# Kernel optimization log

Hardware: AMD Instinct MI355X
Metric: run time of the kernel (lower is better)

The kernel has to match this reference:

```python
"""Hybrid bidirectional encoder block (1 layer) with parallel gated token mixers and a PEER channel mixer.

Per layer l:
  h    = RMSNorm(x)
  proj = h @ W_in            single combined projection, columns partitioned into
                             [HGRN2 q | HGRN2 i | HGRN2 f_fwd | HGRN2 f_bwd | HGRN2 out-gate |
                              conv B | conv C | conv h | memory-attn q | 3 merge gates]
  A: bidirectional HGRN2 (4 heads, state 128x128, chunkwise), group RMSNorm, swish output gate
  B: short gated conv  y = B * conv3(C * h), centred depthwise width-3
  M: 4-head cross-attention into 256 memory tokens (mem)
  each branch projected to D_MODEL, merged with per-channel sigmoid gates, one output projection
  x    = x + W_out(sum_n sigmoid(g_n) * W_n(branch_n))
  x    = x + PEER(RMSNorm(x))   8 heads, product keys 128x128 -> 16384 single-neuron experts
  y    = RMSNorm_final(x)
Inputs: x (BATCH, SEQ, D_MODEL), mem (BATCH, 256, D_MODEL), per-layer weights.
Output: (BATCH, SEQ, D_MODEL).
"""
import jax, jax.numpy as jnp
from jax import lax

D_MODEL = 1024
BATCH = 16
SEQ = 2048
DEPTH = 1

EPS = 1e-6
N_MEM = 256
BRANCH_WIDTH = 512
N_BRANCH = 3
HG_HEADS = 4
HG_DK = 128
HG_DV = 128
HG_WIDTH = HG_HEADS * HG_DV
HG_CHUNK = 64
SC_WIDTH = BRANCH_WIDTH
SC_KERNEL = 3
MX_HEADS = 4
MX_HD = 128
MX_WIDTH = MX_HEADS * MX_HD
IN_SPLITS = tuple(BRANCH_WIDTH * i for i in range(1, 10))
IN_COLS = 9 * BRANCH_WIDTH + N_BRANCH * D_MODEL
PEER_HEADS = 8
PEER_NKEYS = 128
PEER_N = PEER_NKEYS * PEER_NKEYS
PEER_DQ = 256
PEER_TOPK = 16
PEER_TOKEN_BLOCK = 128


def rms_norm(x, g):
    xf = x.astype(jnp.float32)
    y = xf * lax.rsqrt(jnp.mean(xf * xf, axis=-1, keepdims=True) + EPS)
    return (y * g.astype(jnp.float32)).astype(x.dtype)


def hgrn2_chunk_scan(q, k, v, log_f):
    """Forward-direction HGRN2 recurrence in chunkwise form (float32).
    S_t = diag(f_t) S_{t-1} + k_t v_t^T,  o_t = S_t^T q_t.
    q, k, log_f: (B, S, H, DK); v: (B, S, H, DV) -> (B, S, H, DV)."""
    B, S, H, _ = q.shape
    C = HG_CHUNK
    n = S // C
    to_chunks = lambda t: t.reshape(B, n, C, H, t.shape[-1]).transpose(0, 3, 1, 2, 4)
    q, k, v, log_f = map(to_chunks, (q, k, v, log_f))
    G = jnp.cumsum(log_f, axis=3)
    G_ref = G[:, :, :, C // 2 - 1:C // 2, :]
    q_r = q * jnp.exp(G - G_ref)
    k_r = k * jnp.exp(G_ref - G)
    scores = jnp.einsum('bhncd,bhnsd->bhncs', q_r, k_r)
    mask = jnp.tril(jnp.ones((C, C), dtype=bool))
    intra = jnp.einsum('bhncs,bhnse->bhnce', jnp.where(mask, scores, 0.0), v)
    G_last = G[:, :, :, -1:, :]
    dS = jnp.einsum('bhncd,bhnce->bhnde', k * jnp.exp(G_last - G), v)
    decay = jnp.exp(G_last[:, :, :, 0, :])

    def step(S_prev, inp):
        dS_c, dec_c = inp
        return dec_c[..., None] * S_prev + dS_c, S_prev

    S0 = jnp.zeros((B, H, q.shape[-1], v.shape[-1]), jnp.float32)
    _, S_start = lax.scan(step, S0, (jnp.moveaxis(dS, 2, 0), jnp.moveaxis(decay, 2, 0)))
    S_start = jnp.moveaxis(S_start, 0, 2)
    inter = jnp.einsum('bhncd,bhnde->bhnce', q * jnp.exp(G), S_start)
    o = intra + inter
    return o.transpose(0, 2, 3, 1, 4).reshape(B, S, H, v.shape[-1])


def hgrn2_direction(q, v, z, lb, reverse):
    """One scan direction with its own forget-gate logits z and lower bound lb."""
    B, S = z.shape[:2]
    zf = z.astype(jnp.float32)
    log_f = jnp.log(lb + (1.0 - lb) * jax.nn.sigmoid(zf))
    k = (1.0 - lb) * jax.nn.sigmoid(-zf)
    heads = lambda t: t.reshape(B, S, HG_HEADS, HG_DK)
    args = (heads(q), heads(k), v.reshape(B, S, HG_HEADS, HG_DV), heads(log_f))
    if reverse:
        args = tuple(jnp.flip(t, axis=1) for t in args)
    o = hgrn2_chunk_scan(*args)
    return jnp.flip(o, axis=1) if reverse else o


def token_mixers(h, mem, w_in, lb, hg_norm_g, sc_conv_w, mem_norm_g, w_mem_kv, w_branch, w_out):
    B, S, _ = h.shape
    proj = h @ w_in
    hq, hi, hf_fwd, hf_bwd, hg, sb, sc, sh, mq, gates = jnp.split(proj, IN_SPLITS, axis=-1)

    q = jax.nn.silu(hq.astype(jnp.float32))
    v = hi.astype(jnp.float32)
    o = hgrn2_direction(q, v, hf_fwd, lb[0], False) + hgrn2_direction(q, v, hf_bwd, lb[1], True)
    o = o * lax.rsqrt(jnp.mean(o * o, axis=-1, keepdims=True) + EPS)
    y_hg = (o.reshape(B, S, HG_WIDTH) * hg_norm_g.astype(jnp.float32)
            * jax.nn.silu(hg.astype(jnp.float32))).astype(h.dtype)

    u = sc * sh
    conv = lax.conv_general_dilated(u, sc_conv_w[:, None, :], window_strides=(1,), padding='SAME',
                                    dimension_numbers=('NWC', 'WIO', 'NWC'),
                                    feature_group_count=SC_WIDTH)
    y_sc = sb * conv

    m = rms_norm(mem, mem_norm_g)
    mk, mv = jnp.split(m @ w_mem_kv, 2, axis=-1)
    qh = mq.reshape(B, S, MX_HEADS, MX_HD)
    kh = mk.reshape(B, N_MEM, MX_HEADS, MX_HD)
    vh = mv.reshape(B, N_MEM, MX_HEADS, MX_HD)
    logits = jnp.einsum('bshd,bmhd->bhsm', qh, kh).astype(jnp.float32) * (MX_HD ** -0.5)
    p = jax.nn.softmax(logits, axis=-1).astype(h.dtype)
    y_mx = jnp.einsum('bhsm,bmhd->bshd', p, vh).reshape(B, S, MX_WIDTH)

    branches = jnp.stack([y_hg, y_sc, y_mx], axis=2)
    projected = jnp.einsum('bsnc,ncd->bsnd', branches, w_branch)
    gate = jax.nn.sigmoid(gates.reshape(B, S, N_BRANCH, D_MODEL))
    merged = jnp.sum(gate * projected, axis=2)
    return merged @ w_out


def peer(h, w_q, sub_keys, u, v):
    """Product-key retrieval over PEER_N single-neuron experts."""
    B, S, D = h.shape
    T = B * S
    hf = h.reshape(T, D)
    q = (hf @ w_q).reshape(T, PEER_HEADS, 2, PEER_DQ // 2).astype(jnp.float32)
    s = jnp.einsum('thpd,hpkd->thpk', q, sub_keys.astype(jnp.float32))
    top_s, top_i = lax.top_k(s, PEER_TOPK)
    cand_s = (top_s[:, :, 0, :, None] + top_s[:, :, 1, None, :]).reshape(T, PEER_HEADS, -1)
    cand_i = (top_i[:, :, 0, :, None] * PEER_NKEYS + top_i[:, :, 1, None, :]).reshape(T, PEER_HEADS, -1)
    best_s, best_pos = lax.top_k(cand_s, PEER_TOPK)
    expert_idx = jnp.take_along_axis(cand_i, best_pos, axis=-1)
    gate = jax.nn.softmax(best_s, axis=-1).astype(h.dtype)

    nb = T // PEER_TOKEN_BLOCK

    def block(args):
        xb, idxb, gb = args
        ub = jnp.take(u, idxb, axis=0)
        act = jax.nn.gelu(jnp.einsum('td,thkd->thk', xb, ub), approximate=False)
        vb = jnp.take(v, idxb, axis=0)
        return jnp.einsum('thk,thkd->td', gb * act, vb)

    out = lax.map(block, (hf.reshape(nb, PEER_TOKEN_BLOCK, D),
                          expert_idx.reshape(nb, PEER_TOKEN_BLOCK, PEER_HEADS, PEER_TOPK),
                          gate.reshape(nb, PEER_TOKEN_BLOCK, PEER_HEADS, PEER_TOPK)))
    return out.reshape(B, S, D)


def setup_inputs(seed: int = 0) -> dict:
    key = jax.random.key(seed)
    ks = jax.random.split(key, 20)
    f32 = jnp.float32
    nrm = lambda k, shape, scale: jax.random.normal(k, shape, f32) * scale
    gain = lambda k, shape: 1.0 + 0.05 * jax.random.normal(k, shape, f32)
    return {
        "x": nrm(ks[0], (BATCH, SEQ, D_MODEL), 1.0),
        "mem": nrm(ks[1], (BATCH, N_MEM, D_MODEL), 1.0),
        "norm_mix_g": gain(ks[2], (DEPTH, D_MODEL)),
        "w_in": nrm(ks[3], (DEPTH, D_MODEL, IN_COLS), D_MODEL ** -0.5),
        "hg_lb": nrm(ks[4], (DEPTH + 1, 2, HG_WIDTH), 0.1),
        "hg_norm_g": gain(ks[5], (DEPTH, HG_WIDTH)),
        "sc_conv_w": nrm(ks[6], (DEPTH, SC_KERNEL, SC_WIDTH), SC_KERNEL ** -0.5),
        "mem_norm_g": gain(ks[7], (DEPTH, D_MODEL)),
        "w_mem_kv": nrm(ks[8], (DEPTH, D_MODEL, 2 * MX_WIDTH), D_MODEL ** -0.5),
        "w_branch": nrm(ks[9], (DEPTH, N_BRANCH, BRANCH_WIDTH, D_MODEL), BRANCH_WIDTH ** -0.5),
        "w_out": nrm(ks[10], (DEPTH, D_MODEL, D_MODEL), D_MODEL ** -0.5),
        "norm_ffn_g": gain(ks[11], (DEPTH, D_MODEL)),
        "peer_w_q": nrm(ks[12], (DEPTH, D_MODEL, PEER_HEADS * PEER_DQ), D_MODEL ** -0.5),
        "peer_sub_keys": nrm(ks[13], (DEPTH, PEER_HEADS, 2, PEER_NKEYS, PEER_DQ // 2), (PEER_DQ // 2) ** -0.5),
        "peer_u": nrm(ks[14], (DEPTH, PEER_N, D_MODEL), D_MODEL ** -0.5),
        "peer_v": nrm(ks[15], (DEPTH, PEER_N, D_MODEL), D_MODEL ** -0.5),
        "final_norm_g": gain(ks[16], (D_MODEL,)),
    }


def reference(x, mem, norm_mix_g, w_in, hg_lb, hg_norm_g, sc_conv_w, mem_norm_g, w_mem_kv,
              w_branch, w_out, norm_ffn_g, peer_w_q, peer_sub_keys, peer_u, peer_v, final_norm_g):
    lb_table = jnp.cumsum(jax.nn.softmax(hg_lb.astype(jnp.float32), axis=0), axis=0)
    for l in range(DEPTH):
        h = rms_norm(x, norm_mix_g[l])
        x = x + token_mixers(h, mem, w_in[l], lb_table[l], hg_norm_g[l], sc_conv_w[l],
                             mem_norm_g[l], w_mem_kv[l], w_branch[l], w_out[l])
        h = rms_norm(x, norm_ffn_g[l])
        x = x + peer(h, peer_w_q[l], peer_sub_keys[l], peer_u[l], peer_v[l])
    return rms_norm(x, final_norm_g)
```

## Files before the change

### kernel.hip

```cpp
#include <hip/hip_runtime.h>
#include <cstdio>
#include <cstdint>

#ifndef MK_N_LAUNCHES
#define MK_N_LAUNCHES 1
#endif

#define LAS __attribute__((address_space(3)))
#define GAS __attribute__((address_space(1)))
typedef unsigned short bf16;
typedef short bf16x8 __attribute__((ext_vector_type(8)));
typedef short s16x4 __attribute__((ext_vector_type(4)));
typedef short v4i16_t __attribute__((ext_vector_type(4)));
typedef float f32x2 __attribute__((ext_vector_type(2)));
typedef float f32x4 __attribute__((ext_vector_type(4)));
typedef float f32x16 __attribute__((ext_vector_type(16)));
typedef unsigned u32x2 __attribute__((ext_vector_type(2)));
typedef unsigned u32x4 __attribute__((ext_vector_type(4)));
typedef __bf16 bf16x2_t __attribute__((ext_vector_type(2)));
typedef GAS unsigned gu32;
#define RLX_AGENT __ATOMIC_RELAXED, __HIP_MEMORY_SCOPE_AGENT
#define DI __device__ __forceinline__

constexpr int D_MODEL = 1024, BATCH = 16, SEQ = 2048, T_ALL = BATCH * SEQ;
// ... 689 lines not shown
#pragma unroll
        for (int ks = 0; ks < 8; ++ks) { const bf16x8 a = *(const LAS bf16x8*)(lds + K_OFF + (32 * kt + r) * KS + (16 * ks + 8 * hh) * 2); X = MFMA32(a, qf[ks], X); }
        float tm = X[0];
#pragma unroll
        for (int i = 1; i < 16; ++i) tm = fmaxf(tm, X[i]);
        tm *= scale;
        const float mn = fmaxf(m_run, tm); float ls = 0.f;
#pragma unroll
        for (int i = 0; i < 16; ++i) ls += __expf(X[i] * scale - mn);
        l_run = l_run * __expf(m_run - mn) + ls; m_run = mn;
    }
    { const float mo = __shfl_xor(m_run, 32), lo = __shfl_xor(l_run, 32); const float m = fmaxf(m_run, mo);
      l_run = l_run * __expf(m_run - m) + lo * __expf(mo - m); m_run = m; }
    const float inv_l = 1.0f / l_run;
    f32x16 O[4];
#pragma unroll
    for (int e = 0; e < 4; ++e)
#pragma unroll
        for (int i = 0; i < 16; ++i) O[e][i] = 0.f;
#pragma unroll 1
    for (int kt = 0; kt < 8; ++kt) {
        f32x16 X;
#pragma unroll
        for (int i = 0; i < 16; ++i) X[i] = 0.f;
#pragma unroll
        for (int ks = 0; ks < 8; ++ks) { const bf16x8 a = *(const LAS bf16x8*)(lds + K_OFF + (32 * kt + r) * KS + (16 * ks + 8 * hh) * 2); X = MFMA32(a, qf[ks], X); }
#pragma unroll
        for (int i = 0; i < 16; ++i) X[i] = __expf(X[i] * scale - m_run) * inv_l;
#pragma unroll
        for (int s2 = 0; s2 < 2; ++s2) { const bf16x8 xs = pack8(X, s2);
#pragma unroll
            for (int e = 0; e < 4; ++e) { const LAS unsigned char* vp = lds + V_OFF + (32 * e + r) * VS + (32 * kt + 16 * s2 + 4 * hh) * 2;
                const bf16x8 pb = cat8(*(const LAS s16x4*)vp, *(const LAS s16x4*)(vp + 16));
                O[e] = MFMA32(xs, pb, O[e]); } }
    }
    bf16* ymx = (bf16*)(F.ws + WS_YMX);
#pragma unroll
    for (int e = 0; e < 4; ++e)
#pragma unroll
        for (int i = 0; i < 16; ++i) ymx[(qrow0 + crow(i, hh)) * 512 + h * 128 + 32 * e + r] = (bf16)f2bf(O[e][i]);
    __syncthreads();
}

DI void conv_phase(Frame& F) {
    F.refresh();
    const bf16* proj = (const bf16*)(F.ws + WS_PROJ); bf16* ysc = (bf16*)(F.ws + WS_YSC); const float* cw = F.sc_conv_w;
    const int gt = F.vcu * 512 + F.tid, NGT = F.G * 512;
    for (int id = gt; id < TG * 64; id += NGT) {
        const int c8 = id & 63, t = id >> 6, ts = t & (SEQ - 1);
        const bf16* pr = proj + (size_t)t * PC + c8 * 8;
        const u32x4 z4 = (u32x4){0u, 0u, 0u, 0u};
        const u32x4 sb = *(const u32x4*)(pr + C_SB), c1 = *(const u32x4*)(pr + C_SC), h1 = *(const u32x4*)(pr + C_SH);
        const u32x4 c0 = ts > 0 ? *(const u32x4*)(pr - PC + C_SC) : z4, h0 = ts > 0 ? *(const u32x4*)(pr - PC + C_SH) : z4;
        const u32x4 c2 = ts < SEQ - 1 ? *(const u32x4*)(pr + PC + C_SC) : z4, h2 = ts < SEQ - 1 ? *(const u32x4*)(pr + PC + C_SH) : z4;
        const f32x4 wa0 = *(const f32x4*)(cw + c8 * 8), wa1 = *(const f32x4*)(cw + c8 * 8 + 4), wb0 = *(const f32x4*)(cw + 512 + c8 * 8), wb1 = *(const f32x4*)(cw + 512 + c8 * 8 + 4),
                    wc0 = *(const f32x4*)(cw + 1024 + c8 * 8), wc1 = *(const f32x4*)(cw + 1024 + c8 * 8 + 4);
        float y[8];
#pragma unroll
        for (int k = 0; k < 4; ++k) {
            const float w0l = k < 2 ? wa0[2 * k] : wa1[2 * k - 4], w0h = k < 2 ? wa0[2 * k + 1] : wa1[2 * k - 3];
            const float w1l = k < 2 ? wb0[2 * k] : wb1[2 * k - 4], w1h = k < 2 ? wb0[2 * k + 1] : wb1[2 * k - 3];
            const float w2l = k < 2 ? wc0[2 * k] : wc1[2 * k - 4], w2h = k < 2 ? wc0[2 * k + 1] : wc1[2 * k - 3];
            y[2 * k]     = bflo(sb[k]) * (w0l * (bflo(c0[k]) * bflo(h0[k])) + w1l * (bflo(c1[k]) * bflo(h1[k])) + w2l * (bflo(c2[k]) * bflo(h2[k])));
            y[2 * k + 1] = bfhi(sb[k]) * (w0h * (bfhi(c0[k]) * bfhi(h0[k])) + w1h * (bfhi(c1[k]) * bfhi(h1[k])) + w2h * (bfhi(c2[k]) * bfhi(h2[k]))); }
        u32x4 o; o.x = cvtpk(y[0], y[1]); o.y = cvtpk(y[2], y[3]); o.z = cvtpk(y[4], y[5]); o.w = cvtpk(y[6], y[7]);
        *(u32x4*)(ysc + (size_t)t * 512 + c8 * 8) = o;
    }
}

DI unsigned ord_key(float v, int idx) { unsigned u = __builtin_bit_cast(unsigned, v); u ^= (u >> 31) ? 0xFFFFFFFFu : 0x80000000u; return (u & 0xFFFFFF80u) | (unsigned)(127 - idx); }
DI float key_val(unsigned k) { unsigned u = k & 0xFFFFFF80u; u = (u & 0x80000000u) ? (u ^ 0x80000000u) : ~u; return __builtin_bit_cast(float, u); }
DI float dot2bf(unsigned a, unsigned b, float c) { return __builtin_amdgcn_fdot2_f32_bf16(__builtin_bit_cast(bf16x2_t, a), __builtin_bit_cast(bf16x2_t, b), c, false); }
DI float dot8(const u32x4& a, const u32x4& b, float c) { c = dot2bf(a.x, b.x, c); c = dot2bf(a.y, b.y, c); c = dot2bf(a.z, b.z, c); return dot2bf(a.w, b.w, c); }
__host__ __device__ constexpr int cand_off(int i) { return i == 0 ? 0 : i == 1 ? 16 : i == 2 ? 24 : i == 3 ? 29 : i == 4 ? 33 : i == 5 ? 36 : i == 6 ? 38 : i == 7 ? 40 : 34 + i; }
__host__ __device__ constexpr int cand_i(int c) { return c < 16 ? 0 : c < 24 ? 1 : c < 29 ? 2 : c < 33 ? 3 : c < 36 ? 4 : c < 38 ? 5 : c < 40 ? 6 : c < 42 ? 7 : c - 34; }
__host__ __device__ constexpr int cand_pos(int c) { return cand_i(c) * 16 + (c - cand_off(cand_i(c))); }

#define PEER_CE(i, j) do { const unsigned hi_ = max(k[i], k[j]), lo_ = min(k[i], k[j]); k[i] = hi_; k[j] = lo_; } while (0)
DI void peer_topk_first(const float* srow, LAS float* ssc, LAS int* six, int lane) {
    const int gq = lane >> 4, li = lane & 15;
    const float* sl = srow + (gq >> 1) * 256 + (gq & 1) * 128 + li * 8;
    f32x4 nva = *(const f32x4*)sl, nvb = *(const f32x4*)(sl + 4);
#pragma unroll 1
    for (int hp = 0; hp < 4; ++hp) {
        const f32x4 va = nva, vb = nvb;
        if (hp < 3) { nva = *(const f32x4*)(sl + 512 * (hp + 1)); nvb = *(const f32x4*)(sl + 512 * (hp + 1) + 4); }
        unsigned k[8];
        k[0] = ord_key(va.x, li * 8 + 0); k[1] = ord_key(va.y, li * 8 + 1); k[2] = ord_key(va.z, li * 8 + 2); k[3] = ord_key(va.w, li * 8 + 3);
        k[4] = ord_key(vb.x, li * 8 + 4); k[5] = ord_key(vb.y, li * 8 + 5); k[6] = ord_key(vb.z, li * 8 + 6); k[7] = ord_key(vb.w, li * 8 + 7);
        PEER_CE(0, 1); PEER_CE(2, 3); PEER_CE(4, 5); PEER_CE(6, 7); PEER_CE(0, 2); PEER_CE(1, 3); PEER_CE(4, 6); PEER_CE(5, 7); PEER_CE(1, 2); PEER_CE(5, 6);
        PEER_CE(0, 4); PEER_CE(1, 5); PEER_CE(2, 6); PEER_CE(3, 7); PEER_CE(2, 4); PEER_CE(3, 5); PEER_CE(1, 2); PEER_CE(3, 4); PEER_CE(5, 6);
        unsigned mine = 0u;
#pragma unroll
        for (int rd = 0; rd < 16; ++rd) {
            const unsigned m = row_max16(k[0]);
            mine = (li == rd) ? m : mine;
            const bool wn = (k[0] == m);
            k[0] = wn ? k[1] : k[0]; k[1] = wn ? k[2] : k[1]; k[2] = wn ? k[3] : k[2]; k[3] = wn ? k[4] : k[3];
            k[4] = wn ? k[5] : k[4]; k[5] = wn ? k[6] : k[5]; k[6] = wn ? k[7] : k[6]; k[7] = wn ? 0u : k[7];
        }
        const int o = ((2 * hp + (gq >> 1)) * 2 + (gq & 1)) * 16 + li;
        ssc[o] = key_val(mine); six[o] = 127 - (int)(mine & 127u);
    }
}
DI void peer_topk_second(const LAS float* ssc, const LAS int* six, LAS int* widx, LAS float* wgate, int lane, int emask) {
    const int ci = cand_i(lane), cj = lane - cand_off(ci); const bool cvalid = lane < 50;
    const int a16 = (lane ^ 16) << 2, a32 = (lane ^ 32) << 2;
#pragma unroll 2
    for (int hd = 0; hd < 8; ++hd) {
        const float a = ssc[(hd * 2) * 16 + ci], bq = ssc[(hd * 2 + 1) * 16 + cj];
        const int ia = six[(hd * 2) * 16 + ci], ib = six[(hd * 2 + 1) * 16 + cj];
        const float cs = a + bq;
        unsigned ck = __builtin_bit_cast(unsigned, cs); ck ^= (ck >> 31) ? 0xFFFFFFFFu : 0x80000000u; ck = cvalid ? ((ck & ~63u) | (unsigned)(63 - lane)) : 0u;
        int rank = 0;
#pragma unroll
        for (int c2 = 0; c2 < 50; ++c2) { const unsigned k2 = (unsigned)__builtin_amdgcn_readlane((int)ck, c2); rank += (int)(k2 > ck); }
        const bool sel = cvalid && rank < 16;
        const float mx = __builtin_bit_cast(float, __builtin_amdgcn_readlane(__builtin_bit_cast(int, cs), 0));
        const float ev = sel ? __builtin_amdgcn_exp2f((cs - mx) * 1.4426950408889634f) : 0.f;
        float sum = row_sum16(ev); sum += bperm_f(a16, sum); sum += bperm_f(a32, sum);
        if (sel) { widx[hd * 16 + rank] = ((ia * 128 + ib) & emask) * 512  ; wgate[hd * 16 + rank] = ev * __builtin_amdgcn_rcpf(sum); }
    }
}
#undef PEER_CE

constexpr float PEER_QSTEP = 0.35f;
constexpr float PEER_U_SCALE = 32.0f / PEER_QSTEP;
constexpr float PEER_UF4_SCALE = 64.0f;
constexpr float PEER_H4_SCALE = 2.0f;
#ifndef PROBE_SKIP
#define PROBE_SKIP 0
#endif
#define PSKIP(b) ((PROBE_SKIP >> (b)) & 1 && dry)
#ifndef PROBE_NODMA
#define PROBE_NODMA 0
#endif
#ifndef PROBE_EMASK
#define PROBE_EMASK 16383
#endif
#ifndef PEER_VARIANT
#define PEER_VARIANT 0
#endif
#ifndef PEER_R
#define PEER_R 16
#endif
#if PEER_R == 32
#define PEER_RM4 28
#elif PEER_R == 16
#define PEER_RM4 12
#elif PEER_R == 64
#define PEER_RM4 60
#endif
constexpr int PEER_NPROD = 2, PEER_NCONS = 8 - PEER_NPROD, PEER_CPP = PEER_NCONS / PEER_NPROD;
constexpr int PEER_SLOT_BYTES = 2048;
constexpr int PEER_FLAG_OFF = PEER_NCONS * 2 * PEER_SLOT_BYTES, PEER_PRIV_OFF = PEER_FLAG_OFF + 64, PEER_PRIV_BYTES = 2560, PEER_RING_OFF = 40960;
static_assert(PEER_PRIV_OFF + PEER_NCONS * PEER_PRIV_BYTES <= PEER_RING_OFF && PEER_RING_OFF + PEER_NCONS * PEER_R * 1024 <= MISC_OFF && PEER_R <= 64 && (PEER_R & (PEER_R - 1)) == 0 && PEER_NCONS % PEER_NPROD == 0, "PEER LDS map");
DI void glds16(const void* gsrc, unsigned lds_dst) { unsigned keep;
    asm volatile("s_mov_b32 %0, m0\n\ts_mov_b32 m0, %2\n\ts_nop 0\n\tglobal_load_lds_dwordx4 %1, off\n\ts_mov_b32 m0, %0" : "=&s"(keep) : "v"(gsrc), "s"(lds_dst) : "memory"); }
DI void glds16s(const void* sbase, unsigned voff, unsigned lds_dst) { unsigned keep;
    asm volatile("s_mov_b32 %0, m0\n\ts_mov_b32 m0, %3\n\ts_nop 0\n\tglobal_load_lds_dwordx4 %1, %2\n\ts_mov_b32 m0, %0" : "=&s"(keep) : "v"(voff), "s"(sbase), "s"(lds_dst) : "memory"); }
DI void glds16s_x4(const void* sbase, unsigned v0, unsigned v1, unsigned v2, unsigned v3, unsigned lds_dst) { unsigned keep;
    asm volatile("s_mov_b32 %0, m0\n\ts_mov_b32 m0, %6\n\ts_nop 0\n\tglobal_load_lds_dwordx4 %1, %5\n\tglobal_load_lds_dwordx4 %2, %5 offset:1024\n\tglobal_load_lds_dwordx4 %3, %5 offset:2048\n\tglobal_load_lds_dwordx4 %4, %5 offset:3072\n\ts_mov_b32 m0, %0"
                 : "=&s"(keep) : "v"(v0), "v"(v1), "v"(v2), "v"(v3), "s"(sbase), "s"(lds_dst) : "memory"); }
#define PEER_STR2(x) #x
#define PEER_STR(x) PEER_STR2(x)
typedef int i32x4 __attribute__((ext_vector_type(4)));
typedef int i32x8 __attribute__((ext_vector_type(8)));
DI void peer_phase(Frame& F, int tg, bool dry) {
    F.refresh();
    __syncthreads();
    const int lane = F.lane, wv = F.wave;
    volatile LAS unsigned* flags = (volatile LAS unsigned*)(F.lds + PEER_FLAG_OFF);
    if (F.tid < 2 * PEER_NCONS) flags[F.tid] = 0u;
    __syncthreads();
    const int NPG = F.G * PEER_NPROD;
    if (wv < PEER_NPROD) {
        const int pg = F.vcu * PEER_NPROD + wv;
        int i = 0;
        for (int tl = pg; tl < TG; tl += NPG, ++i) {
            float tch0 = 0.f;
            if (tl + NPG < TG) tch0 = ((const float*)(F.ws + WS_S) + (size_t)(tl + NPG) * 2048)[lane * 32];
            const int cidx = wv * PEER_CPP + (i % PEER_CPP), slot = (i / PEER_CPP) & 1;
            LAS float* ssc = (LAS float*)(F.lds + (cidx * 2 + slot) * PEER_SLOT_BYTES); LAS int* six = (LAS int*)(F.lds + (cidx * 2 + slot) * PEER_SLOT_BYTES + 1024);
            while (flags[cidx * 2 + slot] != 0u) __builtin_amdgcn_s_sleep(2);
            asm volatile("" ::: "memory");
            if (!PSKIP(0)) peer_topk_first((const float*)(F.ws + WS_S) + (size_t)tl * 2048, ssc, six, lane);
            asm volatile("s_waitcnt lgkmcnt(0)" :: "v"(tch0) : "memory");
            if (lane == 0) flags[cidx * 2 + slot] = 1u;
        }
    } else {
        const unsigned char* Ub = F.ws + WS_U; const unsigned char* Vb = F.ws + WS_V; const unsigned lo16 = 16u * (unsigned)(lane & 31);
        const int a16 = (lane ^ 16) << 2, a32 = (lane ^ 32) << 2; const int grp = lane >> 4;
        const int cidx = wv - PEER_NPROD, myprod = cidx / PEER_CPP, myr = cidx % PEER_CPP;
        LAS int* sidx = (LAS int*)(F.lds + PEER_PRIV_OFF + cidx * PEER_PRIV_BYTES); LAS float* sgate = (LAS float*)(F.lds + PEER_PRIV_OFF + cidx * PEER_PRIV_BYTES + 512);
        LAS unsigned char* ring = F.lds + PEER_RING_OFF + cidx * (PEER_R * 1024);
        const unsigned ringb = (unsigned)(uintptr_t)ring;
        LAS unsigned char* hrow = F.lds + PEER_PRIV_OFF + cidx * PEER_PRIV_BYTES + 1536;
        unsigned usw[4];
#pragma unroll
        for (int q = 0; q < 4; ++q) usw[q] = 16u * (unsigned)((lane & 31) ^ (2 * q + (lane >> 5))) + (4096u - 1024u * q);
        const LAS unsigned char* uadr[4];
#pragma unroll
        for (int j = 0; j < 4; ++j) uadr[j] = ring + (lane & 15) * 512 + 64 * (j ^ ((lane & 15) >> 2)) + 16 * (grp ^ (lane & 3));
        const int pg = F.vcu * PEER_NPROD + myprod, TSTEP = NPG * PEER_CPP;
        int kslot = 0;
        for (int tl = pg + myr * NPG; tl < TG; tl += TSTEP, ++kslot) {
            const size_t t = (size_t)tg * TG + tl;
            float tch1 = 0.f, tch2 = 0.f, tch3 = 0.f;
            if (tl + TSTEP < TG) { const size_t tn = t + TSTEP; tch1 = (F.out + tn * 1024)[(lane & 31) * 32];
                tch2 = ((const float*)((const bf16*)(F.ws + WS_XG) + tn * 1024))[(lane & 15) * 32]; tch3 = ((const float*)(F.ws + WS_SSP) + tn * 16)[lane & 15]; }
            const f32x4* sp = (const f32x4*)((const float*)(F.ws + WS_SSP) + t * 16);
            const f32x4 s0 = sp[0], s1 = sp[1], s2 = sp[2], s3 = sp[3];
            const float ssx = ((s0[0] + s0[1]) + (s0[2] + s0[3])) + ((s1[0] + s1[1]) + (s1[2] + s1[3])) + ((s2[0] + s2[1]) + (s2[2] + s2[3])) + ((s3[0] + s3[1]) + (s3[2] + s3[3]));
            const float hs = __builtin_amdgcn_rsqf(ssx * (1.0f / 1024.0f) + EPS) * PEER_H4_SCALE;
            { const bf16* xr = (const bf16*)(F.ws + WS_XG) + t * 1024 + 16 * lane; const u32x4 w0 = *(const u32x4*)xr, w1 = *(const u32x4*)(xr + 8);
              u32x2 hq;
              hq.x = __builtin_amdgcn_cvt_scalef32_pk_fp4_f32(0u, bflo(w0[0]) * hs, bfhi(w0[0]) * hs, 1.0f, 0); hq.x = __builtin_amdgcn_cvt_scalef32_pk_fp4_f32(hq.x, bflo(w0[1]) * hs, bfhi(w0[1]) * hs, 1.0f, 1);
              hq.x = __builtin_amdgcn_cvt_scalef32_pk_fp4_f32(hq.x, bflo(w0[2]) * hs, bfhi(w0[2]) * hs, 1.0f, 2); hq.x = __builtin_amdgcn_cvt_scalef32_pk_fp4_f32(hq.x, bflo(w0[3]) * hs, bfhi(w0[3]) * hs, 1.0f, 3);
              hq.y = __builtin_amdgcn_cvt_scalef32_pk_fp4_f32(0u, bflo(w1[0]) * hs, bfhi(w1[0]) * hs, 1.0f, 0); hq.y = __builtin_amdgcn_cvt_scalef32_pk_fp4_f32(hq.y, bflo(w1[1]) * hs, bfhi(w1[1]) * hs, 1.0f, 1);
              hq.y = __builtin_amdgcn_cvt_scalef32_pk_fp4_f32(hq.y, bflo(w1[2]) * hs, bfhi(w1[2]) * hs, 1.0f, 2); hq.y = __builtin_amdgcn_cvt_scalef32_pk_fp4_f32(hq.y, bflo(w1[3]) * hs, bfhi(w1[3]) * hs, 1.0f, 3);
              *(LAS u32x2*)(hrow + 8 * lane) = hq; }
            const float ascale = 1.0f / (PEER_H4_SCALE * PEER_UF4_SCALE);
            const int slot = kslot & 1;
            while (flags[cidx * 2 + slot] != 1u) __builtin_amdgcn_s_sleep(2);
            asm volatile("" ::: "memory");
            if (!PSKIP(1)) peer_topk_second((const LAS float*)(F.lds + (cidx * 2 + slot) * PEER_SLOT_BYTES), (const LAS int*)(F.lds + (cidx * 2 + slot) * PEER_SLOT_BYTES + 1024), sidx, sgate, lane, dry ? PROBE_EMASK : 16383);
            asm volatile("s_waitcnt lgkmcnt(0)" ::: "memory");
            if (lane == 0) flags[cidx * 2 + slot] = 0u;
#define PEER_ISSUE4V(pp0) do { if (PROBE_NODMA && dry) break; const int pp_ = (pp0); const LAS int* ip_ = sidx + 2 * (pp_ & 63) + (lane >> 5); \
                const unsigned v0_ = (unsigned)ip_[0] + lo16 + 4096u, v1_ = (unsigned)ip_[2] + lo16 + 3072u, v2_ = (unsigned)ip_[4] + lo16 + 2048u, v3_ = (unsigned)ip_[6] + lo16 + 1024u; \
                glds16s_x4(Vb - 4096, v0_, v1_, v2_, v3_, (unsigned)__builtin_amdgcn_readfirstlane((int)(ringb + (unsigned)(pp_ & (PEER_R - 1)) * 1024u))); } while (0)
#define PEER_ISSUE4U(pp0, hi8) do { if (PROBE_NODMA && dry) break; const int pp_ = (pp0); const LAS int* ip_ = sidx + 2 * pp_ + (lane >> 5); \
                const unsigned v0_ = (unsigned)ip_[0] + (usw[0] ^ (hi8)), v1_ = (unsigned)ip_[2] + (usw[1] ^ (hi8)), v2_ = (unsigned)ip_[4] + (usw[2] ^ (hi8)), v3_ = (unsigned)ip_[6] + (usw[3] ^ (hi8)); \
                glds16s_x4(Ub - 4096, v0_, v1_, v2_, v3_, (unsigned)__builtin_amdgcn_readfirstlane((int)(ringb + (unsigned)(pp_ & (PEER_R - 1)) * 1024u))); } while (0)
            PEER_ISSUE4U(0, 0u); PEER_ISSUE4U(4, 128u); PEER_ISSUE4U(8, 0u); PEER_ISSUE4U(12, 128u);
            i32x4 hA[8];
#pragma unroll
            for (int ks = 0; ks < 8; ++ks) hA[ks] = *(const LAS i32x4*)(hrow + 64 * ks + 16 * grp);
            float dotA = 0.f, dotB = 0.f;
#pragma unroll 1
            for (int tp = PSKIP(2) ? 4 : 0; tp < 4; ++tp) {
#pragma unroll
                for (int par = 0; par < 2; ++par) { const int tt = 2 * tp + par;
                    asm volatile("s_waitcnt vmcnt(8)" ::: "memory");
                    f32x4 acc = {0.f, 0.f, 0.f, 0.f};
#pragma unroll
                    for (int ks = 0; ks < 8; ++ks) { const i32x4 b_ = *(const LAS i32x4*)(uadr[ks & 3] + 256 * (ks >> 2) + 8192 * par);
                        const i32x8 b8_ = {b_.x, b_.y, b_.z, b_.w, 0, 0, 0, 0};
                        const i32x8 a8_ = {hA[ks].x, hA[ks].y, hA[ks].z, hA[ks].w, 0, 0, 0, 0};
                        acc = __builtin_amdgcn_mfma_scale_f32_16x16x128_f8f6f4(a8_, b8_, acc, 4  , 4  , 0, 127, 0, 127); }
                    dotA = (tt == grp) ? acc[0] : dotA; dotB = (tt == grp + 4) ? acc[0] : dotB;
                    __builtin_amdgcn_sched_barrier(0);
                    if (tp < 3) { PEER_ISSUE4U(8 * tt + 16, 0u); PEER_ISSUE4U(8 * tt + 20, 128u); } else { PEER_ISSUE4V(64 + 8 * par); PEER_ISSUE4V(64 + 8 * par + 4); }
                    __builtin_amdgcn_sched_barrier(0); }
            }
            unsigned loA, hiA, loB, hiB; float bscA, bscB;
            { const float av = dotA * ascale, bv = dotB * ascale;
              const float cA = sgate[lane] * (0.5f * av * (1.0f + erff(av * 0.70710678118654752f))), cB = sgate[64 + lane] * (0.5f * bv * (1.0f + erff(bv * 0.70710678118654752f)));
              const float mxA = __builtin_bit_cast(float, row_max16(__builtin_bit_cast(unsigned, fabsf(cA)))), mxB = __builtin_bit_cast(float, row_max16(__builtin_bit_cast(unsigned, fabsf(cB))));
              const float qsA = mxA > 0.f ? 7.0f * __builtin_amdgcn_rcpf(mxA) : 0.f, qsB = mxB > 0.f ? 7.0f * __builtin_amdgcn_rcpf(mxB) : 0.f;
              const unsigned cqA = ((unsigned)(int)__builtin_rintf(cA * qsA) & 15u) << (4 * (lane & 7)), cqB = ((unsigned)(int)__builtin_rintf(cB * qsB) & 15u) << (4 * (lane & 7));
              loA = (lane & 8) ? 0u : cqA; hiA = (lane & 8) ? cqA : 0u; loB = (lane & 8) ? 0u : cqB; hiB = (lane & 8) ? cqB : 0u;
              loA |= dpp_u<0xB1>(loA); loA |= dpp_u<0x4E>(loA); loA |= dpp_u<0x141>(loA); loA |= dpp_u<0x140>(loA);
              hiA |= dpp_u<0xB1>(hiA); hiA |= dpp_u<0x4E>(hiA); hiA |= dpp_u<0x141>(hiA); hiA |= dpp_u<0x140>(hiA);
              loB |= dpp_u<0xB1>(loB); loB |= dpp_u<0x4E>(loB); loB |= dpp_u<0x141>(loB); loB |= dpp_u<0x140>(loB);
              hiB |= dpp_u<0xB1>(hiB); hiB |= dpp_u<0x4E>(hiB); hiB |= dpp_u<0x141>(hiB); hiB |= dpp_u<0x140>(hiB);
              bscA = mxA * (1.0f / 7.0f); bscB = mxB * (1.0f / 7.0f); }
            float* xo = F.out + t * 1024 + lane;
            float* xst = dry ? (float*)(F.ws + WS_PROJ + (128u << 20)) + (size_t)tl * 1024 + lane : xo;
            float xa[16];
#pragma unroll
            for (int cb = 0; cb < 16; ++cb) xa[cb] = xo[64 * cb];
            float oacc[16];
#pragma unroll
            for (int cb = 0; cb < 16; ++cb) oacc[cb] = 0.f;
            typedef int i32x2 __attribute__((ext_vector_type(2)));
#pragma unroll 1
            for (int vb = PSKIP(3) ? 8 : 0; vb < 8; ++vb) {
                if (vb < 7) asm volatile("s_waitcnt vmcnt(8)" ::: "memory"); else asm volatile("s_waitcnt vmcnt(0)" ::: "memory");
                const int sl_ = 16 * (vb & 3);
                const int clo = __builtin_amdgcn_readlane((int)(vb < 4 ? loA : loB), sl_), chi = __builtin_amdgcn_readlane((int)(vb < 4 ? hiA : hiB), sl_);
                const float bsc = __builtin_bit_cast(float, __builtin_amdgcn_readlane(__builtin_bit_cast(int, vb < 4 ? bscA : bscB), sl_));
                const LAS unsigned char* rowp = ring + (16 * (vb & 1) + (lane & 15)) * 512 + 8 * (lane >> 4);
#pragma unroll
                for (int cb = 0; cb < 16; ++cb) {
                    const i32x2 tr = __builtin_amdgcn_ds_read_tr4_b64_v2i32((LAS i32x2*)(rowp + 32 * cb));
                    const int ai = __builtin_amdgcn_sdot8(chi, tr.y, __builtin_amdgcn_sdot8(clo, tr.x, 0, false), false);
                    oacc[cb] += (float)ai * bsc;
                }
                if (vb < 6) { PEER_ISSUE4V(64 + 8 * vb + 16); PEER_ISSUE4V(64 + 8 * vb + 20); }
            }
#undef PEER_ISSUE4U
#undef PEER_ISSUE4V
            const float* gfp = F.final_norm_g + lane;
            float ss = 0.f;
#pragma unroll
            for (int cb = 0; cb < 16; ++cb) { xa[cb] = xa[cb] + oacc[cb] * (1.0f / PEER_U_SCALE); ss += xa[cb] * xa[cb]; }
            ss = row_sum16(ss); ss += bperm_f(a16, ss); ss += bperm_f(a32, ss);
            const float rf = __builtin_amdgcn_rsqf(ss * (1.0f / 1024.0f) + EPS);
#pragma unroll
            for (int cb = 0; cb < 16; ++cb) xst[64 * cb] = xa[cb] * rf * gfp[64 * cb];
            asm volatile("" :: "v"(tch1), "v"(tch2), "v"(tch3));
        }
    }
}

DI void convert_uv(Frame& F, int part, int nparts, int cu, int ncu) {
    F.refresh();
    const int gt = cu * 512 + F.tid, NGT = ncu * 512, per = (2 * 16384 * 64) / nparts;
    for (int id = part * per + gt; id < (part + 1) * per; id += NGT) {
        const int which = id >> 20, off = (id & ((1 << 20) - 1)) * 16;
        const float* src = (which ? F.peer_v : F.peer_u) + off; unsigned char* dst = F.ws + (which ? WS_V : WS_U) + off / 2;
        u32x2 o;
        if (which == 0) {
#pragma unroll
            for (int q = 0; q < 2; ++q) { const f32x4 v0 = *(const f32x4*)(src + 8 * q) * PEER_UF4_SCALE, v1 = *(const f32x4*)(src + 8 * q + 4) * PEER_UF4_SCALE;
                unsigned pk = __builtin_amdgcn_cvt_scalef32_pk_fp4_f32(0u, v0.x, v0.y, 1.0f, 0); pk = __builtin_amdgcn_cvt_scalef32_pk_fp4_f32(pk, v0.z, v0.w, 1.0f, 1);
                pk = __builtin_amdgcn_cvt_scalef32_pk_fp4_f32(pk, v1.x, v1.y, 1.0f, 2); pk = __builtin_amdgcn_cvt_scalef32_pk_fp4_f32(pk, v1.z, v1.w, 1.0f, 3); o[q] = pk; }
        } else {
#pragma unroll
            for (int q = 0; q < 2; ++q) { const f32x4 v0 = *(const f32x4*)(src + 8 * q) * PEER_U_SCALE, v1 = *(const f32x4*)(src + 8 * q + 4) * PEER_U_SCALE; unsigned pk = 0u;
#pragma unroll
                for (int k = 0; k < 4; ++k) { pk |= ((unsigned)(int)__builtin_rintf(fminf(fmaxf(v0[k], -7.f), 7.f)) & 15u) << (4 * k); pk |= ((unsigned)(int)__builtin_rintf(fminf(fmaxf(v1[k], -7.f), 7.f)) & 15u) << (16 + 4 * k); }
                o[q] = pk; }
        }
        *(u32x2*)dst = o;
    }
}

constexpr int N_PHASES = 19;
struct Args { const float* in[17]; float* out; unsigned char* ws; int ph_lo, ph_hi; };

__global__ void __launch_bounds__(NWAVES * 64, 2) fwd_kernel(Args args) {
    extern __shared__ __attribute__((aligned(16))) unsigned char lds_raw[];
    Frame F;
    F.lds = (LAS unsigned char*)lds_raw;
    F.tid = threadIdx.x; F.lane = F.tid & 63; F.wave = __builtin_amdgcn_readfirstlane(F.tid >> 6);
    F.G = gridDim.x; { const int bx = blockIdx.x; F.vcu = (F.G % 8 == 0) ? (bx % 8) * (F.G / 8) + bx / 8 : bx; }
    F.x = args.in[0]; F.mem = args.in[1]; F.norm_mix_g = args.in[2]; F.w_in = args.in[3]; F.hg_lb = args.in[4]; F.hg_norm_g = args.in[5]; F.sc_conv_w = args.in[6];
    F.mem_norm_g = args.in[7]; F.w_mem_kv = args.in[8]; F.w_branch = args.in[9]; F.w_out = args.in[10]; F.norm_ffn_g = args.in[11]; F.peer_w_q = args.in[12];
    F.peer_sub_keys = args.in[13]; F.peer_u = args.in[14]; F.peer_v = args.in[15]; F.final_norm_g = args.in[16];
    F.out = args.out; F.ws = args.ws;
    volatile LAS unsigned* MISC = (volatile LAS unsigned*)(F.lds + MISC_OFF);
    for (int u = F.tid; u < (LDS_BYTES - MISC_OFF) / 4; u += NWAVES * 64) MISC[u] = 0u;
    __syncthreads();
    unsigned* barw = (unsigned*)(F.ws + WS_CTL) + CW_BAR;
    XcdBarrier bar; bar.bar = barw; bar.x = 0; bar.st = nullptr;
    const bool one_launch = (args.ph_hi - args.ph_lo) > 1;
    if (one_launch) bar = xcd_barrier_post(barw, MISC + 8);
    const int lo = args.ph_lo, hi = args.ph_hi;
#define IN(k) (lo <= (k) && (k) < hi)
#ifndef PMASK
#define PMASK 0x3ff
#endif
#define PC_(c) ((PMASK >> (c)) & 1)
#ifndef REP_MASK
#define REP_MASK 0
#endif
#define REPS(c) for (int rep_ = 0; rep_ < 1 + 2 * ((REP_MASK >> (c)) & 1); ++rep_)
#define SEAM(k) do { if (IN(k) && IN((k) + 1)) xcd_barrier(bar); } while (0)
    unsigned char* ws = F.ws;
    const int G = F.G, cid = (int)blockIdx.x;

    if (PC_(0) && IN(0)) { REPS(0) p0_prologue(F); } SEAM(0);

#pragma unroll 1
    for (int g = 0; g < NGRP; ++g) {
        const int pb = 1 + 6 * g;
        if (PC_(1) && IN(pb)) REPS(1) {
            pg8::InOrder S; S.init(TG, PC, G, cid); S.H = (const char*)(ws + WS_XG) + (size_t)g * TG * 1024 * 2; S.Win = (const char*)(ws + WS_WIN); S.Mn = (const char*)(ws + WS_MN); S.Wkv = (const char*)(ws + WS_WKV); S.n_extra = (g == 0) ? 64 : 0;
            pg8::EpiIn E{(bf16*)(ws + WS_PROJ), (bf16*)(ws + WS_KMEM), (bf16*)(ws + WS_VT)};
            pg8::gemm_phase<pg8::EpiIn, pg8::InOrder, true, true>(F.lds, pg8::Gemm{1024, 1024, 1024}, S, E);
            if (cid >= 128) convert_uv(F, g, NGRP, cid - 128, G - 128);
        } SEAM(pb);
        if (PC_(2) && IN(pb + 1)) REPS(2) {
            for (int it = F.vcu * 4; it < BG * 4 * NCHUNK; it += G * 4) { for (int k = 0; k < 4; ++k) hgrn_a_item(F, it + k, k < 3); }
            for (int it = F.vcu; it < BG * 4 * 8; it += G) attn_item(F, g, it);
            conv_phase(F);
        } SEAM(pb + 1);
        if (PC_(3) && IN(pb + 2)) { REPS(3) hgrn_scan(F); } SEAM(pb + 2);
        if (PC_(4) && IN(pb + 3)) REPS(4) { for (int it = F.vcu * 4; it < BG * 4 * NCHUNK; it += G * 4) { for (int k = 0; k < 4; ++k) hgrn_c_item(F, it + k, k < 3); } } SEAM(pb + 3);
// ... 51 lines not shown
```

Measured before the change: 2.235 ms.

## Replace static PEER consumer token assignment with LDS atomic work queue

PEER consumer waves previously owned a fixed subset of tokens, each fed through a pair of per-consumer slots. Now producers fill a shared ring of 12 slots tagged with a sequence number, and consumers claim the next token through an LDS atomic counter. This is meant to balance load across consumer waves when top-k or gather times vary per token. It adds an atomic per token, and ordering slips between consumers could stall producers waiting on slot reuse.

```diff
diff --git a/kernel.hip b/kernel.hip
--- a/kernel.hip
+++ b/kernel.hip
@@ -865,8 +865,9 @@
 #define PEER_RM4 60
 #endif
 constexpr int PEER_NPROD = 2, PEER_NCONS = 8 - PEER_NPROD, PEER_CPP = PEER_NCONS / PEER_NPROD;
+constexpr int PEER_NQ = 2 * PEER_NCONS;
 constexpr int PEER_SLOT_BYTES = 2048;
-constexpr int PEER_FLAG_OFF = PEER_NCONS * 2 * PEER_SLOT_BYTES, PEER_PRIV_OFF = PEER_FLAG_OFF + 64, PEER_PRIV_BYTES = 2560, PEER_RING_OFF = 40960;
+constexpr int PEER_FLAG_OFF = PEER_NQ * PEER_SLOT_BYTES, PEER_PRIV_OFF = PEER_FLAG_OFF + 64, PEER_PRIV_BYTES = 2560, PEER_RING_OFF = 40960;
 static_assert(PEER_PRIV_OFF + PEER_NCONS * PEER_PRIV_BYTES <= PEER_RING_OFF && PEER_RING_OFF + PEER_NCONS * PEER_R * 1024 <= MISC_OFF && PEER_R <= 64 && (PEER_R & (PEER_R - 1)) == 0 && PEER_NCONS % PEER_NPROD == 0, "PEER LDS map");
 DI void glds16(const void* gsrc, unsigned lds_dst) { unsigned keep;
     asm volatile("s_mov_b32 %0, m0\n\ts_mov_b32 m0, %2\n\ts_nop 0\n\tglobal_load_lds_dwordx4 %1, off\n\ts_mov_b32 m0, %0" : "=&s"(keep) : "v"(gsrc), "s"(lds_dst) : "memory"); }
@@ -884,7 +885,7 @@
     __syncthreads();
     const int lane = F.lane, wv = F.wave;
     volatile LAS unsigned* flags = (volatile LAS unsigned*)(F.lds + PEER_FLAG_OFF);
-    if (F.tid < 2 * PEER_NCONS) flags[F.tid] = 0u;
+    if (F.tid <= PEER_NQ) flags[F.tid] = 0u;
     __syncthreads();
     const int NPG = F.G * PEER_NPROD;
     if (wv < PEER_NPROD) {
@@ -893,18 +894,18 @@
         for (int tl = pg; tl < TG; tl += NPG, ++i) {
             float tch0 = 0.f;
             if (tl + NPG < TG) tch0 = ((const float*)(F.ws + WS_S) + (size_t)(tl + NPG) * 2048)[lane * 32];
-            const int cidx = wv * PEER_CPP + (i % PEER_CPP), slot = (i / PEER_CPP) & 1;
-            LAS float* ssc = (LAS float*)(F.lds + (cidx * 2 + slot) * PEER_SLOT_BYTES); LAS int* six = (LAS int*)(F.lds + (cidx * 2 + slot) * PEER_SLOT_BYTES + 1024);
-            while (flags[cidx * 2 + slot] != 0u) __builtin_amdgcn_s_sleep(2);
+            const int q = PEER_NPROD * i + wv, slot = q % PEER_NQ;
+            LAS float* ssc = (LAS float*)(F.lds + slot * PEER_SLOT_BYTES); LAS int* six = (LAS int*)(F.lds + slot * PEER_SLOT_BYTES + 1024);
+            while (flags[slot] != 0u) __builtin_amdgcn_s_sleep(2);
             asm volatile("" ::: "memory");
             if (!PSKIP(0)) peer_topk_first((const float*)(F.ws + WS_S) + (size_t)tl * 2048, ssc, six, lane);
             asm volatile("s_waitcnt lgkmcnt(0)" :: "v"(tch0) : "memory");
-            if (lane == 0) flags[cidx * 2 + slot] = 1u;
+            if (lane == 0) flags[slot] = (unsigned)q + 1u;
         }
     } else {
         const unsigned char* Ub = F.ws + WS_U; const unsigned char* Vb = F.ws + WS_V; const unsigned lo16 = 16u * (unsigned)(lane & 31);
         const int a16 = (lane ^ 16) << 2, a32 = (lane ^ 32) << 2; const int grp = lane >> 4;
-        const int cidx = wv - PEER_NPROD, myprod = cidx / PEER_CPP, myr = cidx % PEER_CPP;
+        const int cidx = wv - PEER_NPROD;
         LAS int* sidx = (LAS int*)(F.lds + PEER_PRIV_OFF + cidx * PEER_PRIV_BYTES); LAS float* sgate = (LAS float*)(F.lds + PEER_PRIV_OFF + cidx * PEER_PRIV_BYTES + 512);
         LAS unsigned char* ring = F.lds + PEER_RING_OFF + cidx * (PEER_R * 1024);
         const unsigned ringb = (unsigned)(uintptr_t)ring;
@@ -915,12 +916,16 @@
         const LAS unsigned char* uadr[4];
 #pragma unroll
         for (int j = 0; j < 4; ++j) uadr[j] = ring + (lane & 15) * 512 + 64 * (j ^ ((lane & 15) >> 2)) + 16 * (grp ^ (lane & 3));
-        const int pg = F.vcu * PEER_NPROD + myprod, TSTEP = NPG * PEER_CPP;
-        int kslot = 0;
-        for (int tl = pg + myr * NPG; tl < TG; tl += TSTEP, ++kslot) {
+        const int NQTOK = PEER_NPROD * (TG / NPG);
+        for (;;) {
+            int q = 0;
+            if (lane == 0) q = (int)__hip_atomic_fetch_add((LAS unsigned*)(F.lds + PEER_FLAG_OFF) + PEER_NQ, 1u, __ATOMIC_RELAXED, __HIP_MEMORY_SCOPE_WORKGROUP);
+            q = __builtin_amdgcn_readfirstlane(q);
+            if (q >= NQTOK) break;
+            const int tl = F.vcu * PEER_NPROD + (q % PEER_NPROD) + (q / PEER_NPROD) * NPG;
             const size_t t = (size_t)tg * TG + tl;
             float tch1 = 0.f, tch2 = 0.f, tch3 = 0.f;
-            if (tl + TSTEP < TG) { const size_t tn = t + TSTEP; tch1 = (F.out + tn * 1024)[(lane & 31) * 32];
+            if (q + PEER_NCONS < NQTOK) { const int qn = q + PEER_NCONS; const size_t tn = (size_t)tg * TG + F.vcu * PEER_NPROD + (qn % PEER_NPROD) + (qn / PEER_NPROD) * NPG; tch1 = (F.out + tn * 1024)[(lane & 31) * 32];
                 tch2 = ((const float*)((const bf16*)(F.ws + WS_XG) + tn * 1024))[(lane & 15) * 32]; tch3 = ((const float*)(F.ws + WS_SSP) + tn * 16)[lane & 15]; }
             const f32x4* sp = (const f32x4*)((const float*)(F.ws + WS_SSP) + t * 16);
             const f32x4 s0 = sp[0], s1 = sp[1], s2 = sp[2], s3 = sp[3];
@@ -934,12 +939,12 @@
               hq.y = __builtin_amdgcn_cvt_scalef32_pk_fp4_f32(hq.y, bflo(w1[2]) * hs, bfhi(w1[2]) * hs, 1.0f, 2); hq.y = __builtin_amdgcn_cvt_scalef32_pk_fp4_f32(hq.y, bflo(w1[3]) * hs, bfhi(w1[3]) * hs, 1.0f, 3);
               *(LAS u32x2*)(hrow + 8 * lane) = hq; }
             const float ascale = 1.0f / (PEER_H4_SCALE * PEER_UF4_SCALE);
-            const int slot = kslot & 1;
-            while (flags[cidx * 2 + slot] != 1u) __builtin_amdgcn_s_sleep(2);
+            const int slot = q % PEER_NQ;
+            while (flags[slot] != (unsigned)q + 1u) __builtin_amdgcn_s_sleep(2);
             asm volatile("" ::: "memory");
-            if (!PSKIP(1)) peer_topk_second((const LAS float*)(F.lds + (cidx * 2 + slot) * PEER_SLOT_BYTES), (const LAS int*)(F.lds + (cidx * 2 + slot) * PEER_SLOT_BYTES + 1024), sidx, sgate, lane, dry ? PROBE_EMASK : 16383);
+            if (!PSKIP(1)) peer_topk_second((const LAS float*)(F.lds + slot * PEER_SLOT_BYTES), (const LAS int*)(F.lds + slot * PEER_SLOT_BYTES + 1024), sidx, sgate, lane, dry ? PROBE_EMASK : 16383);
             asm volatile("s_waitcnt lgkmcnt(0)" ::: "memory");
-            if (lane == 0) flags[cidx * 2 + slot] = 0u;
+            if (lane == 0) flags[slot] = 0u;
 #define PEER_ISSUE4V(pp0) do { if (PROBE_NODMA && dry) break; const int pp_ = (pp0); const LAS int* ip_ = sidx + 2 * (pp_ & 63) + (lane >> 5); \
                 const unsigned v0_ = (unsigned)ip_[0] + lo16 + 4096u, v1_ = (unsigned)ip_[2] + lo16 + 3072u, v2_ = (unsigned)ip_[4] + lo16 + 2048u, v3_ = (unsigned)ip_[6] + lo16 + 1024u; \
                 glds16s_x4(Vb - 4096, v0_, v1_, v2_, v3_, (unsigned)__builtin_amdgcn_readfirstlane((int)(ringb + (unsigned)(pp_ & (PEER_R - 1)) * 1024u))); } while (0)
```

After: 2.228 ms. No clear change (-0.3%).
